# Optimization experiments

Hardware: AMD Instinct MI355X
Metric: run time of the kernel (lower is better)

## Reference

```python
"""One layer of a hybrid autoregressive decoder trunk (parallel gated branches).

Inputs:
  x : (BATCH, SEQ, D_MODEL) residual stream
  p : (DEPTH, BATCH, SEQ, PLE_DIM) per-layer input embeddings
  plus per-layer weights stacked along a leading DEPTH axis.
Output: (BATCH, SEQ, D_MODEL).

Per layer:
  h = RMSNorm(x)
  [q k v | B C u | gate_attn gate_conv] = h @ W_in        (one combined projection)
  y_attn = W_attn_out( StickBreakingAttn(q, k, v) )       (8 heads x 64, strictly causal)
  y_conv = W_conv_out( B * causal_dwconv3( C * u ) )      (512 channels, 8 groups)
  m = sigmoid(gate_attn) * y_attn + sigmoid(gate_conv) * y_conv
  x = x + RMSNorm(m @ W_o)
  x = x + RMSNorm( relu(RMSNorm(x) @ W_up)^2 @ W_down )
  x = x + sigmoid(RMSNorm(x) @ W_pg) * (p[i] @ W_pp)
"""
import jax, jax.numpy as jnp
from jax import lax
import numpy as np

D_MODEL = 1024
BATCH = 4
SEQ = 8192
DEPTH = 1

N_ATTN_HEADS = 8
HEAD_DIM = 64
ATTN_WIDTH = N_ATTN_HEADS * HEAD_DIM
CONV_WIDTH = 512
CONV_K = 3
D_FF = 4 * D_MODEL
PLE_DIM = 256
Q_BLOCK = 128
EPS = 1e-6
SPLIT_SIZES = (ATTN_WIDTH, ATTN_WIDTH, ATTN_WIDTH, CONV_WIDTH, CONV_WIDTH, CONV_WIDTH, D_MODEL, D_MODEL)
SPLIT_POINTS = tuple(int(v) for v in np.cumsum(SPLIT_SIZES)[:-1])
D_IN = sum(SPLIT_SIZES)


def rms_norm(x, g):
    xf = x.astype(jnp.float32)
    var = jnp.mean(xf * xf, axis=-1, keepdims=True)
    return (xf * lax.rsqrt(var + EPS) * g.astype(jnp.float32)).astype(x.dtype)


def stick_breaking_attention(q, k, v):
    b, h, s, dh = q.shape
    nblk = s // Q_BLOCK
    scale = dh ** -0.5
    kf = k.astype(jnp.float32)
    vf = v.astype(jnp.float32)
    q_blocks = q.reshape(b, h, nblk, Q_BLOCK, dh).transpose(2, 0, 1, 3, 4)
    key_pos = jnp.arange(s, dtype=jnp.int32)
    starts = jnp.arange(nblk, dtype=jnp.int32) * Q_BLOCK

    def block(args):
        qb, start = args
        z = jnp.einsum('bhqd,bhkd->bhqk', qb.astype(jnp.float32), kf) * scale
        q_pos = start + jnp.arange(Q_BLOCK, dtype=jnp.int32)
        causal = key_pos[None, :] < q_pos[:, None]
        log_beta = jax.nn.log_sigmoid(z)
        log_keep = jnp.where(causal, log_beta - z, 0.0)
        between = lax.cumsum(log_keep, axis=3, reverse=True) - log_keep
        w = jnp.where(causal, jnp.exp(log_beta + between), 0.0)
        return jnp.einsum('bhqk,bhkd->bhqd', w, vf)

    out = lax.map(block, (q_blocks, starts))
    return out.transpose(1, 2, 0, 3, 4).reshape(b, h, s, dh).astype(q.dtype)


def causal_depthwise_conv(u, w):
    c = u.shape[-1]
    return lax.conv_general_dilated(
        u, w[:, None, :].astype(u.dtype), window_strides=(1,),
        padding=((CONV_K - 1, 0),), dimension_numbers=('NWC', 'WIO', 'NWC'),
        feature_group_count=c)


def setup_inputs(seed: int = 0) -> dict:
    key = jax.random.key(seed)
    ks = jax.random.split(key, 20)
    f32 = jnp.float32

    def nrm(k, shape, fan_in):
        return jax.random.normal(k, shape, f32) * (fan_in ** -0.5)

    def gain(k, shape):
        return jnp.ones(shape, f32) + 0.05 * jax.random.normal(k, shape, f32)

    return {
        'x': jax.random.normal(ks[0], (BATCH, SEQ, D_MODEL), f32),
        'p': jax.random.normal(ks[1], (DEPTH, BATCH, SEQ, PLE_DIM), f32),
        'g_pre_mix': gain(ks[2], (DEPTH, D_MODEL)),
        'w_in': nrm(ks[3], (DEPTH, D_MODEL, D_IN), D_MODEL),
        'b_gate': 0.1 * jax.random.normal(ks[4], (DEPTH, 2 * D_MODEL), f32),
        'w_conv': nrm(ks[5], (DEPTH, CONV_K, CONV_WIDTH), CONV_K),
        'w_attn_out': nrm(ks[6], (DEPTH, ATTN_WIDTH, D_MODEL), ATTN_WIDTH),
        'w_conv_out': nrm(ks[7], (DEPTH, CONV_WIDTH, D_MODEL), CONV_WIDTH),
        'w_o': nrm(ks[8], (DEPTH, D_MODEL, D_MODEL), D_MODEL),
        'g_post_mix': gain(ks[9], (DEPTH, D_MODEL)),
        'g_pre_mlp': gain(ks[10], (DEPTH, D_MODEL)),
        'w_up': nrm(ks[11], (DEPTH, D_MODEL, D_FF), D_MODEL),
        'w_down': nrm(ks[12], (DEPTH, D_FF, D_MODEL), D_FF),
        'g_post_mlp': gain(ks[13], (DEPTH, D_MODEL)),
        'g_ple': gain(ks[14], (DEPTH, D_MODEL)),
        'w_ple_gate': nrm(ks[15], (DEPTH, D_MODEL, D_MODEL), D_MODEL),
        'w_ple_proj': nrm(ks[16], (DEPTH, PLE_DIM, D_MODEL), PLE_DIM),
    }


def reference(x, p, g_pre_mix, w_in, b_gate, w_conv, w_attn_out, w_conv_out, w_o,
              g_post_mix, g_pre_mlp, w_up, w_down, g_post_mlp, g_ple, w_ple_gate, w_ple_proj):
    bsz, seq, _ = x.shape
    for i in range(DEPTH):
        h = rms_norm(x, g_pre_mix[i])
        proj = h @ w_in[i]
        q, k, v, cb, cc, cu, ga, gc = jnp.split(proj, SPLIT_POINTS, axis=-1)

        def heads(t):
            return t.reshape(bsz, seq, N_ATTN_HEADS, HEAD_DIM).transpose(0, 2, 1, 3)

        o = stick_breaking_attention(heads(q), heads(k), heads(v))
        o = o.transpose(0, 2, 1, 3).reshape(bsz, seq, ATTN_WIDTH)
        y_attn = o @ w_attn_out[i]

        y_conv = (cb * causal_depthwise_conv(cc * cu, w_conv[i])) @ w_conv_out[i]

        gates = jax.nn.sigmoid(jnp.concatenate([ga, gc], axis=-1) + b_gate[i])
        gate_attn, gate_conv = jnp.split(gates, 2, axis=-1)
        mixed = (gate_attn * y_attn + gate_conv * y_conv) @ w_o[i]
        x = x + rms_norm(mixed, g_post_mix[i])

        h = rms_norm(x, g_pre_mlp[i])
        f = jnp.square(jax.nn.relu(h @ w_up[i])) @ w_down[i]
        x = x + rms_norm(f, g_post_mlp[i])

        ple_gate = jax.nn.sigmoid(rms_norm(x, g_ple[i]) @ w_ple_gate[i])
        x = x + ple_gate * (p[i] @ w_ple_proj[i])
    return x
```

## Files before the change

kernel.hip:

```cpp
#include <hip/hip_runtime.h>
#include <hip/hip_cooperative_groups.h>
#include <cstdio>
#include <cstdint>
namespace cg = cooperative_groups;
namespace pg8 {
#define PG8_LAS __attribute__((address_space(3)))
typedef unsigned short bf16_t;
typedef short bf16x8 __attribute__((ext_vector_type(8)));
typedef float f32x4 __attribute__((ext_vector_type(4)));
typedef unsigned u32x4 __attribute__((ext_vector_type(4)));
constexpr int BM = 256, BK = 64, HALF = 128, HTB = HALF * BK * 2  , STAGE_BYTES = 8 * HTB, NXCD = 8, WGM = 8;

__host__ __device__ __forceinline__ int lds_byte(int r, int c) { const int st = (r >> 4) * 2 + (c >> 5), rr = r & 15, cc = c & 31, ob = rr * 64 + cc * 2; return st * 1024 + (ob ^ (((ob >> 9) & 1) << 5)); }
__host__ __device__ __forceinline__ void stage_rc(int b, int& R, int& C) { const int st = b / 1024, sb = b % 1024, swz = sb ^ (((sb >> 9) & 1) << 5); R = (st >> 1) * 16 + swz / 64; C = (st & 1) * 32 + (swz % 64) / 2; }
__host__ __device__ __forceinline__ int perm32(int rho) { const int n = rho >> 4, i = rho & 15; return 8 * (i >> 2) + 4 * n + (i & 3); }

struct Unit { int pm, pn; };
struct Gemm { const bf16_t* A; const bf16_t* Bt; int M, N, K; };

struct StaticOrder {
    int nM, nN, nwg, G, c;
    __host__ __device__ void init(int M, int N, int G_, int c_) { nM = M / BM; nN = N / BM; nwg = nM * nN; G = G_; c = c_; }
    __host__ __device__ bool next(int i, Unit& u) const {
        const long L = (long)i * G + c; if (L >= nwg) return false;
        int wgid = (int)L; { const int q = nwg / NXCD, r = nwg % NXCD, xcd = wgid % NXCD, off = wgid / NXCD; wgid = (xcd < r ? xcd * (q + 1) : r * (q + 1) + (xcd - r) * q) + off; }
        const int nig = WGM * nN, gid = wgid / nig, fm = gid * WGM, gsz = (nM - fm) < WGM ? (nM - fm) : WGM;
        u.pm = fm + ((wgid % nig) % gsz); u.pn = (wgid % nig) / gsz; return true;
    }
    __device__ __forceinline__ void a_ready(const Unit&) const {}
    __device__ __forceinline__ void done(const Unit&) const {}
};

__device__ __forceinline__ unsigned cvt_pk_bf16(float lo, float hi) { unsigned r; asm volatile("v_cvt_pk_bf16_f32 %0, %1, %2" : "=v"(r) : "v"(lo), "v"(hi)); return r; }
typedef float f32x2 __attribute__((ext_vector_type(2)));
typedef __bf16 bf16x2_t __attribute__((ext_vector_type(2)));
__device__ __forceinline__ unsigned pk_bf16(float lo, float hi) { f32x2 v = {lo, hi}; bf16x2_t b = __builtin_convertvector(v, bf16x2_t); return __builtin_bit_cast(unsigned, b); }
__device__ __forceinline__ float bf_lo(unsigned w) { return __uint_as_float(w << 16); }
__device__ __forceinline__ float bf_hi(unsigned w) { return __uint_as_float(w & 0xffff0000u); }
__device__ __forceinline__ float sigmoidf_fast(float x) { return __builtin_amdgcn_rcpf(1.0f + __builtin_amdgcn_exp2f(-1.4426950408889634f * x)); }
__device__ __forceinline__ u32x4 pack8(const f32x4 a, const f32x4 b) { u32x4 w; w.x = pk_bf16(a[0], a[1]); w.y = pk_bf16(a[2], a[3]); w.z = pk_bf16(b[0], b[1]); w.w = pk_bf16(b[2], b[3]); return w; }
__device__ __forceinline__ void unpack8(const u32x4 w, f32x4& a, f32x4& b) { a = (f32x4){bf_lo(w.x), bf_hi(w.x), bf_lo(w.y), bf_hi(w.y)}; b = (f32x4){bf_lo(w.z), bf_hi(w.z), bf_lo(w.w), bf_hi(w.w)}; }

template <class F> struct EpiTile8 {
    static constexpr bool PERM = true, AFTER_DRAIN = false;
    F f;
    __device__ __forceinline__ void operator()(const f32x4 (&acc)[2][2][4][2], const Unit& u, int wr, int wc, int fr, int fq) const {
        const int row0 = u.pm * BM + wr * 64 + fr, col0 = u.pn * BM + wc * 32 + 8 * fq;
#pragma unroll
        for (int ai = 0; ai < 2; ++ai)
#pragma unroll
            for (int m = 0; m < 4; ++m)
#pragma unroll
                for (int bj = 0; bj < 2; ++bj) f(row0 + ai * HALF + m * 16, col0 + bj * HALF, u.pn, acc[ai][bj][m][0], acc[ai][bj][m][1]);
    }
};
struct FProj { bf16_t* O; const float* bgate;
    __device__ __forceinline__ void operator()(int row, int col, int pn, f32x4 v0, f32x4 v1) const {
        if (pn >= 12) { const f32x4 b0 = *(const f32x4*)(bgate + col - 3072), b1 = *(const f32x4*)(bgate + col - 3072 + 4);
#pragma unroll
            for (int i = 0; i < 4; ++i) { v0[i] = sigmoidf_fast(v0[i] + b0[i]); v1[i] = sigmoidf_fast(v1[i] + b1[i]); } }
        *(u32x4*)(O + (size_t)row * 5120 + col) = pack8(v0, v1); } };
struct FMixA { bf16_t* MB; const bf16_t* G;
    __device__ __forceinline__ void operator()(int row, int col, int, f32x4 v0, f32x4 v1) const {
        f32x4 g0, g1; unpack8(*(const u32x4*)(G + (size_t)row * 5120 + col), g0, g1);
        *(u32x4*)(MB + (size_t)row * 1024 + col) = pack8(v0 * g0, v1 * g1); } };
struct FMixC { bf16_t* MB; const bf16_t* G;
    __device__ __forceinline__ void operator()(int row, int col, int, f32x4 v0, f32x4 v1) const {
        f32x4 g0, g1, m0, m1; unpack8(*(const u32x4*)(G + (size_t)row * 5120 + col), g0, g1); unpack8(*(const u32x4*)(MB + (size_t)row * 1024 + col), m0, m1);
        *(u32x4*)(MB + (size_t)row * 1024 + col) = pack8(m0 + v0 * g0, m1 + v1 * g1); } };
template <int ACT  > struct FStore { bf16_t* O; int ldc;
    __device__ __forceinline__ void operator()(int row, int col, int, f32x4 v0, f32x4 v1) const {
        if (ACT == 1) {
#pragma unroll
            for (int i = 0; i < 4; ++i) { const float a = fmaxf(v0[i], 0.f), b = fmaxf(v1[i], 0.f); v0[i] = a * a; v1[i] = b * b; } }
        if (ACT == 2) {
#pragma unroll
            for (int i = 0; i < 4; ++i) { v0[i] = sigmoidf_fast(v0[i]); v1[i] = sigmoidf_fast(v1[i]); } }
        *(u32x4*)(O + (size_t)row * ldc + col) = pack8(v0, v1); } };
struct FFinal { float* out; const bf16_t* GB;
    __device__ __forceinline__ void operator()(int row, int col, int, f32x4 v0, f32x4 v1) const {
        f32x4 g0, g1; unpack8(*(const u32x4*)(GB + (size_t)row * 1024 + col), g0, g1);
        float* p = out + (size_t)row * 1024 + col; const f32x4 x0 = *(const f32x4*)p, x1 = *(const f32x4*)(p + 4);
        *(f32x4*)p = x0 + g0 * v0; *(f32x4*)(p + 4) = x1 + g1 * v1; } };

template <class Epi, class Sched, bool ALIGN_EPI = false, bool SP2 = false>
__device__ __forceinline__ void gemm_phase(PG8_LAS unsigned char* lds, const Gemm g, const Sched& S, const Epi& E) {
    const int tid = threadIdx.x, wid = __builtin_amdgcn_readfirstlane(tid >> 6), lane = tid & 63, wr = wid >> 2, wc = wid & 3, fr = lane & 15, fq = lane >> 4;
    const int K = g.K, nt = K / BK;
    unsigned voffA[2], voffB[2];
#pragma unroll
    for (int i = 0; i < 2; ++i) { int R, C; stage_rc(tid * 16 + i * 8192, R, C); const int Rb = Epi::PERM ? ((R & ~31) + perm32(R & 31)) : R;
        voffA[i] = (unsigned)(R * K + C) * 2u; voffB[i] = (unsigned)(Rb * K + C) * 2u; }
    const size_t kstep = (size_t)(BK * 2);
    const size_t hstep = (size_t)HALF * K * 2;
    const size_t tstep = 2 * hstep;
    const unsigned ldsw = (unsigned)wid * 1024u;
    const int aoff = lds_byte(wr * 64 + fr, fq * 8), boff = lds_byte(wc * 32 + fr, fq * 8);
#define PG8_SA(b, h) (((b) * 2 + (h)) * HTB)
#define PG8_SB(b, h) ((4 + (b) * 2 + (h)) * HTB)
#define PG8_STAGE(bufoff, gbase, voff) do { _Pragma("unroll") for (int _i = 0; _i < 2; ++_i) \
        __builtin_amdgcn_global_load_lds((const unsigned*)((const char*)(gbase) + (voff)[_i]), (PG8_LAS unsigned*)(lds + (bufoff) + ldsw + _i * 8192), 16, 0, 0); } while (0)
#define PG8_LDA(dst, b, h) do { _Pragma("unroll") for (int m = 0; m < 4; ++m) _Pragma("unroll") for (int k = 0; k < 2; ++k) dst[m][k] = *(const PG8_LAS bf16x8*)(lds + PG8_SA(b, h) + aoff + m * 2048 + k * 1024); } while (0)
#define PG8_LDB(dst, b, h) do { _Pragma("unroll") for (int n = 0; n < 2; ++n) _Pragma("unroll") for (int k = 0; k < 2; ++k) dst[n][k] = *(const PG8_LAS bf16x8*)(lds + PG8_SB(b, h) + boff + n * 2048 + k * 1024); } while (0)
#define PG8_MMA(ai, bj, At, Bt) do { __builtin_amdgcn_s_setprio(1); _Pragma("unroll") for (int m = 0; m < 4; ++m) _Pragma("unroll") for (int n = 0; n < 2; ++n) _Pragma("unroll") for (int k = 0; k < 2; ++k) \
        acc[ai][bj][m][n] = __builtin_amdgcn_mfma_f32_16x16x32_bf16(Bt[n][k], At[m][k], acc[ai][bj][m][n], 0, 0, 0); __builtin_amdgcn_s_setprio(0); } while (0)
#define PG8_WAIT_V(n) asm volatile("s_waitcnt vmcnt(" #n ")" ::: "memory")
#define PG8_WAIT_L(n) asm volatile("s_waitcnt lgkmcnt(" #n ")" ::: "memory")
#define PG8_BAR __builtin_amdgcn_s_barrier()
#define PG8_SCHED __builtin_amdgcn_sched_barrier(0)
    Unit cur, nxt; int ui = 0;
    if (!S.next(0, cur)) return;
    f32x4 acc[2][2][4][2];
#pragma unroll
    for (int a = 0; a < 2; ++a)
#pragma unroll
        for (int b = 0; b < 2; ++b)
#pragma unroll
            for (int m = 0; m < 4; ++m)
#pragma unroll
                for (int n = 0; n < 2; ++n) acc[a][b][m][n] = (f32x4){0.f, 0.f, 0.f, 0.f};
    bf16x8 At[4][2], B0[2][2], B1[2][2];
    const char* cA = (const char*)g.A + (size_t)cur.pm * tstep; const char* cB = (const char*)g.Bt + (size_t)cur.pn * tstep;
    S.a_ready(cur);
    if constexpr (SP2) {
        PG8_STAGE(PG8_SB(0, 0), cB, voffB); PG8_STAGE(PG8_SB(0, 1), cB + hstep, voffB); PG8_STAGE(PG8_SA(0, 0), cA, voffA); PG8_STAGE(PG8_SA(0, 1), cA + hstep, voffA);
        if (wr == 1) PG8_BAR;
        PG8_WAIT_V(2); PG8_BAR;
        PG8_STAGE(PG8_SB(1, 0), cB + kstep, voffB); PG8_STAGE(PG8_SA(1, 0), cA + kstep, voffA); PG8_STAGE(PG8_SB(1, 1), cB + hstep + kstep, voffB);
        PG8_WAIT_V(6); PG8_BAR;
    } else {
        PG8_STAGE(PG8_SB(0, 0), cB, voffB); PG8_STAGE(PG8_SA(0, 0), cA, voffA); PG8_STAGE(PG8_SB(0, 1), cB + hstep, voffB); PG8_STAGE(PG8_SA(0, 1), cA + hstep, voffA);
        if (wr == 1) PG8_BAR;
        PG8_WAIT_V(4); PG8_BAR;
        PG8_STAGE(PG8_SB(1, 0), cB + kstep, voffB); PG8_STAGE(PG8_SA(1, 0), cA + kstep, voffA); PG8_STAGE(PG8_SB(1, 1), cB + hstep + kstep, voffB);
        PG8_WAIT_V(6); PG8_BAR;
    }
    for (;;) {
        const bool has_next = S.next(ui + 1, nxt);
        const char* nA = has_next ? (const char*)g.A + (size_t)nxt.pm * tstep : cA; const char* nB = has_next ? (const char*)g.Bt + (size_t)nxt.pn * tstep : cB;
        for (int t = 0; t < nt; t += 2) {
            const bool last = (t == nt - 2);
            const char* a1 = cA + (size_t)(t + 1) * kstep;
            const char* a2 = last ? nA : cA + (size_t)(t + 2) * kstep; const char* b2 = last ? nB : cB + (size_t)(t + 2) * kstep;
            const char* a3 = a2 + kstep; const char* b3 = b2 + kstep;
            if (last && has_next) S.a_ready(nxt);
            if constexpr (SP2) {
            PG8_LDB(B0, 0, 0); PG8_LDB(B1, 0, 1); PG8_SCHED; PG8_LDA(At, 0, 0); PG8_STAGE(PG8_SA(1, 1), a1 + hstep, voffA);
            PG8_WAIT_V(8); PG8_WAIT_L(0); PG8_BAR; PG8_MMA(0, 0, At, B0); PG8_MMA(0, 1, At, B1); PG8_BAR; PG8_SCHED;
            PG8_LDA(At, 0, 1); PG8_STAGE(PG8_SB(0, 0), b2, voffB); PG8_STAGE(PG8_SB(0, 1), b2 + hstep, voffB); PG8_STAGE(PG8_SA(0, 0), a2, voffA);
            PG8_WAIT_V(8); PG8_WAIT_L(0); PG8_BAR; PG8_MMA(1, 0, At, B0); PG8_MMA(1, 1, At, B1); PG8_BAR; PG8_SCHED;
            PG8_LDB(B0, 1, 0); PG8_LDB(B1, 1, 1); PG8_SCHED; PG8_LDA(At, 1, 0); PG8_STAGE(PG8_SA(0, 1), a2 + hstep, voffA);
            PG8_WAIT_V(8); PG8_WAIT_L(0); PG8_BAR; PG8_MMA(0, 0, At, B0); PG8_MMA(0, 1, At, B1); PG8_BAR; PG8_SCHED;
            PG8_LDA(At, 1, 1); PG8_STAGE(PG8_SB(1, 0), b3, voffB); PG8_STAGE(PG8_SB(1, 1), b3 + hstep, voffB); PG8_STAGE(PG8_SA(1, 0), a3, voffA);
            PG8_WAIT_V(8); PG8_WAIT_L(0); PG8_BAR; PG8_MMA(1, 0, At, B0); PG8_MMA(1, 1, At, B1); PG8_BAR; PG8_SCHED;
            } else {
            PG8_LDB(B0, 0, 0); PG8_SCHED; PG8_LDA(At, 0, 0); PG8_STAGE(PG8_SA(1, 1), a1 + hstep, voffA);
            PG8_WAIT_L(8); PG8_BAR; PG8_WAIT_L(0); PG8_MMA(0, 0, At, B0); PG8_BAR; PG8_SCHED;
            PG8_LDB(B1, 0, 1); PG8_STAGE(PG8_SB(0, 0), b2, voffB);
            PG8_BAR; PG8_WAIT_L(0); PG8_MMA(0, 1, At, B1); PG8_BAR;
            PG8_LDA(At, 0, 1); PG8_STAGE(PG8_SA(0, 0), a2, voffA);
            PG8_BAR; PG8_WAIT_L(0); PG8_MMA(1, 0, At, B0); PG8_BAR; PG8_SCHED;
            PG8_STAGE(PG8_SB(0, 1), b2 + hstep, voffB);
            PG8_WAIT_V(6); PG8_BAR; PG8_MMA(1, 1, At, B1); PG8_BAR;
            PG8_LDB(B0, 1, 0); PG8_SCHED; PG8_LDA(At, 1, 0); PG8_STAGE(PG8_SA(0, 1), a2 + hstep, voffA);
            PG8_WAIT_L(8); PG8_BAR; PG8_WAIT_L(0); PG8_MMA(0, 0, At, B0); PG8_BAR; PG8_SCHED;
            PG8_LDB(B1, 1, 1); PG8_STAGE(PG8_SB(1, 0), b3, voffB);
            PG8_BAR; PG8_WAIT_L(0); PG8_MMA(0, 1, At, B1); PG8_BAR;
            PG8_LDA(At, 1, 1); PG8_STAGE(PG8_SA(1, 0), a3, voffA);
            PG8_BAR; PG8_WAIT_L(0); PG8_MMA(1, 0, At, B0); PG8_BAR; PG8_SCHED;
            PG8_STAGE(PG8_SB(1, 1), b3 + hstep, voffB);
            PG8_WAIT_V(6); PG8_BAR; PG8_MMA(1, 1, At, B1); PG8_BAR;
            }
        }
        if constexpr (ALIGN_EPI) { if (wr == 0) PG8_BAR; }
        if constexpr (!Epi::AFTER_DRAIN) { E(acc, cur, wr, wc, fr, fq); S.done(cur); }
        if (!has_next) break;
#pragma unroll
        for (int a = 0; a < 2; ++a)
#pragma unroll
            for (int b = 0; b < 2; ++b)
#pragma unroll
                for (int m = 0; m < 4; ++m)
#pragma unroll
                    for (int n = 0; n < 2; ++n) acc[a][b][m][n] = (f32x4){0.f, 0.f, 0.f, 0.f};
        cur = nxt; cA = nA; cB = nB; ++ui;
        if constexpr (ALIGN_EPI) { if (wr == 1) PG8_BAR; }
    }
    PG8_WAIT_V(0);
    if constexpr (!ALIGN_EPI) { if (wr == 0) PG8_BAR; }
    PG8_BAR;
    if constexpr (Epi::AFTER_DRAIN) { E.fused(acc, cur, wr, wc, fr, fq, lds, wid, lane); S.done(cur); }
#undef PG8_SA
#undef PG8_SB
#undef PG8_STAGE
#undef PG8_LDA
#undef PG8_LDB
#undef PG8_MMA
#undef PG8_WAIT_V
#undef PG8_WAIT_L
#undef PG8_BAR
#undef PG8_SCHED
}
}

constexpr int NWAVES = 8;
constexpr int BATCH = 4, SEQ = 8192, D = 1024, M = BATCH * SEQ, DIN = 5120, FF = 4096, PLE = 256, AW = 512, NH = 8, HD = 64;
constexpr float EPS = 1e-6f;
constexpr int C_Q = 0, C_K = 512, C_V = 1024, C_CB = 1536, C_CC = 2048, C_CU = 2560, C_GA = 3072, C_GC = 4096;
constexpr size_t MiB = 1u << 20;
constexpr size_t WS_WIN = 1 * MiB, WS_WA = 11 * MiB, WS_WC = 12 * MiB, WS_WO = 13 * MiB, WS_WUP = 15 * MiB, WS_WDN = 23 * MiB, WS_WPG = 31 * MiB, WS_WPP = 33 * MiB;
constexpr size_t WS_R1 = 34 * MiB;
constexpr size_t WS_R2 = 98 * MiB;
constexpr size_t WS_R3 = 162 * MiB;
constexpr size_t WS_PB = 482 * MiB;
constexpr size_t WS_END = 498 * MiB;
constexpr int RING_BYTES = 131072, LDS_BYTES = 147456;

#define GAS __attribute__((address_space(1)))
#define LAS __attribute__((address_space(3)))
typedef unsigned short bf16;
typedef unsigned v4u __attribute__((ext_vector_type(4)));
typedef unsigned v2u __attribute__((ext_vector_type(2)));
typedef float f32x4 __attribute__((ext_vector_type(4)));
typedef float f32x16 __attribute__((ext_vector_type(16)));
typedef short bf16x8 __attribute__((ext_vector_type(8)));
using pg8::pk_bf16; using pg8::bf_lo; using pg8::bf_hi;
#define LDS_WAIT() asm volatile("s_waitcnt lgkmcnt(0)" ::: "memory")

#define XB_TMO      128
#define XB_XCNT(j)  (256  + 64 * (j))
#define XB_XSUB(j)  (1280 + 64 * (j))
#define XB_XGEN(j)  (2304 + 64 * (j))
#define XB_TOP      3328
#define XB_TOPGEN   3392
#define XCD_BAR_WORDS 3456
#define XB_SPIN_CAP (1u << 18)

__device__ __forceinline__ unsigned xb_ld(unsigned* p)              { return __hip_atomic_load(p, __ATOMIC_RELAXED, __HIP_MEMORY_SCOPE_AGENT); }
__device__ __forceinline__ unsigned xb_add(unsigned* p, unsigned v) { return __hip_atomic_fetch_add(p, v, __ATOMIC_RELAXED, __HIP_MEMORY_SCOPE_AGENT); }
__device__ __forceinline__ unsigned xb_xcc_id() { return (unsigned)__builtin_amdgcn_s_getreg((3 << 11) | 20) & 0xFu; }
#define XB_SPIN(cond, bar) do { unsigned _sp = 0; while (cond) { __builtin_amdgcn_s_sleep(1); \
    if ((++_sp & 255u) == 0u) { if (xb_ld(&(bar)[XB_TMO])) break; if (_sp > XB_SPIN_CAP) { atomicAdd(&(bar)[XB_TMO], 1u); break; } } } } while (0)

struct XcdBarrier {
    unsigned* bar; unsigned x;
    volatile LAS unsigned* st;
};

__device__ __forceinline__ XcdBarrier xcd_barrier_post(unsigned* bar, volatile LAS unsigned* st) {
    XcdBarrier b; b.bar = bar; b.x = xb_xcc_id(); b.st = st;
    if (threadIdx.x == 0) (void)xb_add(&bar[XB_XCNT(b.x)], 1u);
    return b;
}
__device__ __forceinline__ void xcd_barrier_complete(unsigned* bar, unsigned x, unsigned& nloc, unsigned& nx) {
    const unsigned G = gridDim.x * gridDim.y * gridDim.z;
    unsigned sum, cnt, mine, sp = 0u;
    for (;;) {
        sum = 0u; cnt = 0u; mine = 0u;
#pragma unroll
        for (unsigned j = 0; j < 16; ++j) { const unsigned c = xb_ld(&bar[XB_XCNT(j)]); sum += c; cnt += (c > 0u) ? 1u : 0u; mine = (j == x) ? c : mine; }
        if (sum == G) break;
        __builtin_amdgcn_s_sleep(1);
        if ((++sp & 255u) == 0u) { if (xb_ld(&bar[XB_TMO])) break; if (sp > XB_SPIN_CAP) { atomicAdd(&bar[XB_TMO], 1u); break; } }
    }
    nloc = mine > 0u ? mine : 1u; nx = cnt > 0u ? cnt : 1u;
}

__device__ __forceinline__ void xcd_barrier(const XcdBarrier& b) {
    asm volatile("s_waitcnt vmcnt(0)" ::: "memory");
    __syncthreads();
    if (threadIdx.x == 0) {
        unsigned* bar = b.bar;
        __builtin_amdgcn_s_waitcnt(0);
        unsigned nloc = b.st[0], nx = b.st[1];
        if (nloc == 0u) { xcd_barrier_complete(bar, b.x, nloc, nx); b.st[0] = nloc; b.st[1] = nx; }
        const unsigned old = xb_add(&bar[XB_XSUB(b.x)], 1u);
        const unsigned gen = old / nloc;
        if (old + 1u == (gen + 1u) * nloc) {
            __builtin_amdgcn_fence(__ATOMIC_RELEASE, "agent");
            asm volatile("s_waitcnt vmcnt(0)" ::: "memory");
            const unsigned og = xb_add(&bar[XB_TOP], 1u);
            const unsigned tg = og / nx;
            if (og + 1u == (tg + 1u) * nx) xb_add(&bar[XB_TOPGEN], 1u);
            else XB_SPIN(xb_ld(&bar[XB_TOPGEN]) == tg, bar);
            __builtin_amdgcn_fence(__ATOMIC_ACQUIRE, "agent");
            xb_add(&bar[XB_XGEN(b.x)], 1u);
            asm volatile("s_waitcnt vmcnt(0)" ::: "memory");
        } else {
            XB_SPIN(xb_ld(&bar[XB_XGEN(b.x)]) == gen, bar);
            __builtin_amdgcn_fence(__ATOMIC_ACQUIRE, "agent");
            asm volatile("s_waitcnt vmcnt(0)" ::: "memory");
        }
    }
    __syncthreads();
}


__device__ __forceinline__ float wave_sum(float v) {
#pragma unroll
    for (int o = 1; o < 64; o <<= 1) v += __shfl_xor(v, o);
    return v;
}
__device__ __forceinline__ void p0_transpose_item(const float* W, int K, int N, bf16* WT, LAS float* scr, int item, int lane) {
    const int nblk = N / 32, kb = item / nblk, nb = item % nblk, k0 = 64 * kb, n0 = 32 * nb;
#pragma unroll 8
    for (int i = 0; i < 32; ++i) { const int kk = 2 * i + (lane >> 5); scr[kk * 33 + (lane & 31)] = W[(size_t)(k0 + kk) * N + n0 + (lane & 31)]; }
    LDS_WAIT(); asm volatile("" ::: "memory");
    const int c = lane & 7;
#pragma unroll
    for (int j = 0; j < 4; ++j) { const int n = (lane >> 3) + 8 * j; const LAS float* s = scr + (8 * c) * 33 + n;
        v4u o; o.x = pk_bf16(s[0 * 33], s[1 * 33]); o.y = pk_bf16(s[2 * 33], s[3 * 33]); o.z = pk_bf16(s[4 * 33], s[5 * 33]); o.w = pk_bf16(s[6 * 33], s[7 * 33]);
        *(v4u*)(WT + (size_t)(n0 + n) * K + k0 + 8 * c) = o; }
    LDS_WAIT(); asm volatile("" ::: "memory");
}
__device__ __forceinline__ void rms_row_to_bf16(const float* xrow, const float* g, bf16* orow, int lane) {
    const f32x4* xr = (const f32x4*)xrow + lane; const f32x4* gr = (const f32x4*)g + lane;
    f32x4 v[4]; float s = 0.f;
#pragma unroll
    for (int j = 0; j < 4; ++j) { v[j] = xr[64 * j]; s += (v[j].x * v[j].x + v[j].y * v[j].y) + (v[j].z * v[j].z + v[j].w * v[j].w); }
    const float rstd = 1.0f / sqrtf(wave_sum(s) * (1.f / D) + EPS);
    v2u* o8 = (v2u*)orow + lane;
#pragma unroll
    for (int j = 0; j < 4; ++j) { const f32x4 gg = gr[64 * j]; v2u w; w.x = pk_bf16(v[j].x * rstd * gg.x, v[j].y * rstd * gg.y); w.y = pk_bf16(v[j].z * rstd * gg.z, v[j].w * rstd * gg.w); o8[64 * j] = w; }
}
__device__ __forceinline__ void res_norm_row(const bf16* yrow, const float* base, float* out, const float* g1, const float* g2, bf16* xn, int lane) {
    const v2u* yr = (const v2u*)yrow + lane; const f32x4* br = (const f32x4*)base + lane; const f32x4* g1r = (const f32x4*)g1 + lane; const f32x4* g2r = (const f32x4*)g2 + lane;
    f32x4 y[4], x[4]; float s = 0.f;
#pragma unroll
    for (int j = 0; j < 4; ++j) { const v2u w = yr[64 * j]; y[j] = (f32x4){bf_lo(w.x), bf_hi(w.x), bf_lo(w.y), bf_hi(w.y)}; x[j] = br[64 * j];
        s += (y[j].x * y[j].x + y[j].y * y[j].y) + (y[j].z * y[j].z + y[j].w * y[j].w); }
    const float rstd = 1.0f / sqrtf(wave_sum(s) * (1.f / D) + EPS);
    float s2 = 0.f;
#pragma unroll
    for (int j = 0; j < 4; ++j) { const f32x4 gg = g1r[64 * j]; x[j] = x[j] + y[j] * rstd * gg; s2 += (x[j].x * x[j].x + x[j].y * x[j].y) + (x[j].z * x[j].z + x[j].w * x[j].w); }
    f32x4* orow = (f32x4*)out + lane;
#pragma unroll
    for (int j = 0; j < 4; ++j) orow[64 * j] = x[j];
    const float rstd2 = 1.0f / sqrtf(wave_sum(s2) * (1.f / D) + EPS);
    v2u* o8 = (v2u*)xn + lane;
#pragma unroll
    for (int j = 0; j < 4; ++j) { const f32x4 gg = g2r[64 * j]; v2u w; w.x = pk_bf16(x[j].x * rstd2 * gg.x, x[j].y * rstd2 * gg.y); w.y = pk_bf16(x[j].z * rstd2 * gg.z, x[j].w * rstd2 * gg.w); o8[64 * j] = w; }
}

#define MFMA32(a, b, c) __builtin_amdgcn_mfma_f32_32x32x16_bf16((a), (b), (c), 0, 0, 0)
__device__ __forceinline__ void attn_unit(const bf16* __restrict__ PROJ, bf16* __restrict__ O, int b, int h, int qt, int lane) {
    const int r = lane & 31, hh = lane >> 5;
    const size_t rowbase = (size_t)b * SEQ;
    const int t0 = qt * 32;
    const bf16* qp = PROJ + (rowbase + t0 + r) * DIN + C_Q + h * HD + 8 * hh;
    bf16x8 qf[4];
#pragma unroll
    for (int ds = 0; ds < 4; ++ds) qf[ds] = *(const bf16x8*)(qp + 16 * ds);
    f32x16 o0, o1;
#pragma unroll
    for (int i = 0; i < 16; ++i) { o0[i] = 0.f; o1[i] = 0.f; }
    float A = 0.f;
    const float L2E = 1.4426950408889634f, LN2 = 0.6931471805599453f;
    for (int kb = qt; kb >= 0; --kb) {
        const int k0 = kb * 32;
        const bf16* kp = PROJ + (rowbase + k0 + r) * DIN + C_K + h * HD + 8 * hh;
        bf16x8 kf[4];
#pragma unroll
        for (int ds = 0; ds < 4; ++ds) kf[ds] = *(const bf16x8*)(kp + 16 * ds);
        const bf16* vp = PROJ + (rowbase + k0 + 4 * hh) * DIN + C_V + h * HD + r;
        bf16x8 va[2][2];
#pragma unroll
        for (int s = 0; s < 2; ++s)
#pragma unroll
            for (int dh = 0; dh < 2; ++dh)
#pragma unroll
                for (int j = 0; j < 8; ++j) va[s][dh][j] = (short)vp[(size_t)(16 * s + 8 * (j >> 2) + (j & 3)) * DIN + 32 * dh];
        f32x16 st;
#pragma unroll
        for (int i = 0; i < 16; ++i) st[i] = 0.f;
#pragma unroll
        for (int ds = 0; ds < 4; ++ds) st = MFMA32(kf[ds], qf[ds], st);
        const bool diag = (kb == qt);
        float lk[16], lb[16];
#pragma unroll
        for (int i = 0; i < 16; ++i) {
            const float z = st[i] * 0.125f;
            const float e = __builtin_amdgcn_exp2f(-fabsf(z) * L2E);
            const float l = __builtin_amdgcn_logf(1.0f + e) * LN2;
            lb[i] = fminf(z, 0.f) - l;
            lk[i] = -fmaxf(z, 0.f) - l;
            if (diag) { const int kk = (i & 3) + 8 * (i >> 2) + 4 * hh; if (!(kk < r)) { lk[i] = 0.f; lb[i] = -INFINITY; } }
        }
        float within[16], c[4], cp[4];
#pragma unroll
        for (int g = 0; g < 4; ++g) { const float s3 = lk[4 * g + 3], s2 = s3 + lk[4 * g + 2], s1 = s2 + lk[4 * g + 1]; c[g] = s1 + lk[4 * g];
            within[4 * g + 3] = 0.f; within[4 * g + 2] = s3; within[4 * g + 1] = s2; within[4 * g] = s1; }
#pragma unroll
        for (int g = 0; g < 4; ++g) cp[g] = __shfl_xor(c[g], 32);
        const float T0 = c[0] + cp[0], T1 = c[1] + cp[1], T2 = c[2] + cp[2], T3 = c[3] + cp[3];
        float suf[4]; suf[3] = 0.f; suf[2] = T3; suf[1] = T3 + T2; suf[0] = suf[1] + T1;
        const float total = suf[0] + T0;
        float w[16];
#pragma unroll
        for (int g = 0; g < 4; ++g) { const float base = A + suf[g] + (hh == 0 ? cp[g] : 0.f);
#pragma unroll
            for (int i = 0; i < 4; ++i) w[4 * g + i] = __builtin_amdgcn_exp2f((lb[4 * g + i] + (base + within[4 * g + i])) * L2E); }
        v4u p0, p1;
        p0.x = pk_bf16(w[0], w[1]); p0.y = pk_bf16(w[2], w[3]); p0.z = pk_bf16(w[4], w[5]); p0.w = pk_bf16(w[6], w[7]);
        p1.x = pk_bf16(w[8], w[9]); p1.y = pk_bf16(w[10], w[11]); p1.z = pk_bf16(w[12], w[13]); p1.w = pk_bf16(w[14], w[15]);
        const bf16x8 x0 = __builtin_bit_cast(bf16x8, p0), x1 = __builtin_bit_cast(bf16x8, p1);
        o0 = MFMA32(va[0][0], x0, o0); o0 = MFMA32(va[1][0], x1, o0);
        o1 = MFMA32(va[0][1], x0, o1); o1 = MFMA32(va[1][1], x1, o1);
        A += total;
        if (__builtin_amdgcn_ballot_w64(A > -88.0f) == 0ull) break;
    }
    bf16* op = O + (rowbase + t0 + r) * AW + h * HD + 4 * hh;
#pragma unroll
    for (int g = 0; g < 4; ++g) {
        v2u a; a.x = pk_bf16(o0[4 * g], o0[4 * g + 1]); a.y = pk_bf16(o0[4 * g + 2], o0[4 * g + 3]); *(v2u*)(op + 8 * g) = a;
        v2u c2; c2.x = pk_bf16(o1[4 * g], o1[4 * g + 1]); c2.y = pk_bf16(o1[4 * g + 2], o1[4 * g + 3]); *(v2u*)(op + 32 + 8 * g) = c2;
    }
}
__device__ __forceinline__ void conv_item(const bf16* __restrict__ PROJ, const float* __restrict__ wconv, bf16* __restrict__ CM, int it) {
    const int cgp = it & 63, run = it >> 6, c0 = cgp * 8; const int t_start = run * 16; const bool first = (t_start % SEQ) == 0;
    f32x4 w0a = *(const f32x4*)(wconv + c0), w0b = *(const f32x4*)(wconv + c0 + 4), w1a = *(const f32x4*)(wconv + AW + c0), w1b = *(const f32x4*)(wconv + AW + c0 + 4),
          w2a = *(const f32x4*)(wconv + 2 * AW + c0), w2b = *(const f32x4*)(wconv + 2 * AW + c0 + 4);
    f32x4 m2a = {0.f, 0.f, 0.f, 0.f}, m2b = m2a, m1a = m2a, m1b = m2a;
    if (!first) {
        f32x4 a0, a1, b0, b1;
        pg8::unpack8(*(const v4u*)(PROJ + (size_t)(t_start - 2) * DIN + C_CC + c0), a0, a1); pg8::unpack8(*(const v4u*)(PROJ + (size_t)(t_start - 2) * DIN + C_CU + c0), b0, b1); m2a = a0 * b0; m2b = a1 * b1;
        pg8::unpack8(*(const v4u*)(PROJ + (size_t)(t_start - 1) * DIN + C_CC + c0), a0, a1); pg8::unpack8(*(const v4u*)(PROJ + (size_t)(t_start - 1) * DIN + C_CU + c0), b0, b1); m1a = a0 * b0; m1b = a1 * b1;
    }
#pragma unroll 4
    for (int t = 0; t < 16; ++t) {
        const bf16* rowp = PROJ + (size_t)(t_start + t) * DIN + c0;
        f32x4 a0, a1, b0, b1, g0, g1;
        pg8::unpack8(*(const v4u*)(rowp + C_CC), a0, a1); pg8::unpack8(*(const v4u*)(rowp + C_CU), b0, b1); pg8::unpack8(*(const v4u*)(rowp + C_CB), g0, g1);
        const f32x4 ma = a0 * b0, mb = a1 * b1;
        const f32x4 ra = g0 * (w0a * m2a + w1a * m1a + w2a * ma), rb = g1 * (w0b * m2b + w1b * m1b + w2b * mb);
        *(v4u*)(CM + (size_t)(t_start + t) * AW + c0) = pg8::pack8(ra, rb);
        m2a = m1a; m2b = m1b; m1a = ma; m1b = mb;
    }
}

struct Args { const float* in[17]; float* out; unsigned char* ws; int ph_lo, ph_hi; };
__global__ void __launch_bounds__(NWAVES * 64, 2) fwd_megakernel(Args args) {
    extern __shared__ __attribute__((aligned(16))) unsigned char lds_raw[];
    LAS unsigned char* lds = (LAS unsigned char*)lds_raw;
    cg::grid_group grid = cg::this_grid();
    const int tid = threadIdx.x, lane = tid & 63, wave = __builtin_amdgcn_readfirstlane(tid >> 6);
    const int G = gridDim.x, bx = blockIdx.x;
    const int gw = bx * NWAVES + wave, NGW = G * NWAVES;
    unsigned char* ws = args.ws;
    const float* x = args.in[0]; const float* p = args.in[1]; const float* g_pre_mix = args.in[2]; const float* w_in = args.in[3]; const float* b_gate = args.in[4];
    const float* w_conv = args.in[5]; const float* w_attn_out = args.in[6]; const float* w_conv_out = args.in[7]; const float* w_o = args.in[8]; const float* g_post_mix = args.in[9];
    const float* g_pre_mlp = args.in[10]; const float* w_up = args.in[11]; const float* w_down = args.in[12]; const float* g_post_mlp = args.in[13]; const float* g_ple = args.in[14];
    const float* w_ple_gate = args.in[15]; const float* w_ple_proj = args.in[16];
    float* out = args.out;
    bf16* Win_t = (bf16*)(ws + WS_WIN); bf16* Wa_t = (bf16*)(ws + WS_WA); bf16* Wc_t = (bf16*)(ws + WS_WC); bf16* Wo_t = (bf16*)(ws + WS_WO);
    bf16* Wup_t = (bf16*)(ws + WS_WUP); bf16* Wdn_t = (bf16*)(ws + WS_WDN); bf16* Wpg_t = (bf16*)(ws + WS_WPG); bf16* Wpp_t = (bf16*)(ws + WS_WPP);
    bf16* R1 = (bf16*)(ws + WS_R1); bf16* R2 = (bf16*)(ws + WS_R2); bf16* R3 = (bf16*)(ws + WS_R3); bf16* PB = (bf16*)(ws + WS_PB);
    bf16* XN = R1; bf16* MB = R1; bf16* Y6 = R1; bf16* GB = R1;
    bf16* OB = R2; bf16* CM = R2 + (size_t)M * AW; bf16* XN2 = R2; bf16* XN3 = R2;
    bf16* PROJ = R3; bf16* Y4 = R3; bf16* HB = R3;
    const int lo = args.ph_lo, hi = args.ph_hi;
    volatile LAS unsigned* bst = (volatile LAS unsigned*)(lds + RING_BYTES + 384);
    if (tid < 2) bst[tid] = 0u;
    __syncthreads();
    if (lo < 0) grid.sync();
    XcdBarrier bar; bar.bar = (unsigned*)ws; bar.x = 0; bar.st = bst;
    if (hi - lo > 1) bar = xcd_barrier_post((unsigned*)ws, bst);
#ifndef PROBE_DUP_MASK
#define PROBE_DUP_MASK 0
#endif
#ifndef PROBE_DUP_SYNC
#define PROBE_DUP_SYNC 0
#endif
#define IN(k) (lo <= (k) && (k) < hi)
#define REP(k) for (int rep_ = 0; rep_ < (((PROBE_DUP_MASK >> (k)) & 1) ? 2 : 1); ++rep_)
#define SEAM(k) do { if (IN(k) && IN((k) + 1)) { xcd_barrier(bar); if (PROBE_DUP_SYNC) xcd_barrier(bar); } } while (0)

    if (IN(0)) REP(0) {
        LAS float* scr = (LAS float*)(lds + wave * 16384);
        constexpr int I_IN = (D / 64) * (DIN / 32), I_A = (AW / 64) * (D / 32), I_O = (D / 64) * (D / 32), I_UP = (D / 64) * (FF / 32), I_DN = (FF / 64) * (D / 32), I_PP = (PLE / 64) * (D / 32);
        constexpr int NITEMS = I_IN + 2 * I_A + 2 * I_O + I_UP + I_DN + I_PP;
        for (int it = gw; it < NITEMS; it += NGW) {
            int r = it;
            if (r < I_IN) { p0_transpose_item(w_in, D, DIN, Win_t, scr, r, lane); continue; } r -= I_IN;
            if (r < I_A) { p0_transpose_item(w_attn_out, AW, D, Wa_t, scr, r, lane); continue; } r -= I_A;
            if (r < I_A) { p0_transpose_item(w_conv_out, AW, D, Wc_t, scr, r, lane); continue; } r -= I_A;
            if (r < I_O) { p0_transpose_item(w_o, D, D, Wo_t, scr, r, lane); continue; } r -= I_O;
            if (r < I_UP) { p0_transpose_item(w_up, D, FF, Wup_t, scr, r, lane); continue; } r -= I_UP;
            if (r < I_DN) { p0_transpose_item(w_down, FF, D, Wdn_t, scr, r, lane); continue; } r -= I_DN;
            if (r < I_O) { p0_transpose_item(w_ple_gate, D, D, Wpg_t, scr, r, lane); continue; } r -= I_O;
            p0_transpose_item(w_ple_proj, PLE, D, Wpp_t, scr, r, lane);
        }
        for (int m = gw; m < M; m += NGW) rms_row_to_bf16(x + (size_t)m * D, g_pre_mix, XN + (size_t)m * D, lane);
        for (int i = bx * (NWAVES * 64) + tid; i < M * PLE / 8; i += G * NWAVES * 64) {
            const f32x4 a = *(const f32x4*)(p + (size_t)i * 8), b2 = *(const f32x4*)(p + (size_t)i * 8 + 4);
            *(v4u*)(PB + (size_t)i * 8) = pg8::pack8(a, b2);
        }
        __syncthreads();
    }
    SEAM(0);
    if (IN(1)) REP(1) {
        pg8::Gemm g{XN, Win_t, M, DIN, D}; pg8::StaticOrder S; S.init(M, DIN, G, bx);
        pg8::EpiTile8<pg8::FProj> E{{PROJ, b_gate}};
        pg8::gemm_phase<pg8::EpiTile8<pg8::FProj>, pg8::StaticOrder, true, true>(lds, g, S, E);
    }
    SEAM(1);
    if (IN(2)) REP(2) {
        constexpr int NQT = SEQ / 32, NUNITS = BATCH * NH * NQT;
        for (int u = gw; u < NUNITS; u += NGW) { const int qt = u % NQT, bh = u / NQT; attn_unit(PROJ, OB, bh / NH, bh % NH, qt, lane); }
        for (int it = bx * (NWAVES * 64) + tid; it < (M / 16) * 64; it += G * NWAVES * 64) conv_item(PROJ, w_conv, CM, it);
        __syncthreads();
    }
    SEAM(2);
    if (IN(3)) REP(3) {
        { pg8::Gemm g{OB, Wa_t, M, D, AW}; pg8::StaticOrder S; S.init(M, D, G, bx);
          pg8::EpiTile8<pg8::FMixA> E{{MB, PROJ + C_GA}};
          pg8::gemm_phase<pg8::EpiTile8<pg8::FMixA>, pg8::StaticOrder, true, true>(lds, g, S, E); }
        { pg8::Gemm g{CM, Wc_t, M, D, AW}; pg8::StaticOrder S; S.init(M, D, G, bx);
          pg8::EpiTile8<pg8::FMixC> E{{MB, PROJ + C_GC}};
          pg8::gemm_phase<pg8::EpiTile8<pg8::FMixC>, pg8::StaticOrder, true, true>(lds, g, S, E); }
    }
    SEAM(3);
    if (IN(4)) REP(4) {
        pg8::Gemm g{MB, Wo_t, M, D, D}; pg8::StaticOrder S; S.init(M, D, G, bx);
        pg8::EpiTile8<pg8::FStore<0>> E{{Y4, D}};
        pg8::gemm_phase<pg8::EpiTile8<pg8::FStore<0>>, pg8::StaticOrder, true, true>(lds, g, S, E);
    }
    SEAM(4);
    if (IN(5)) REP(5) {
        for (int m = gw; m < M; m += NGW) res_norm_row(Y4 + (size_t)m * D, x + (size_t)m * D, out + (size_t)m * D, g_post_mix, g_pre_mlp, XN2 + (size_t)m * D, lane);
        __syncthreads();
    }
    SEAM(5);
    if (IN(6)) REP(6) {
        pg8::Gemm g{XN2, Wup_t, M, FF, D}; pg8::StaticOrder S; S.init(M, FF, G, bx);
        pg8::EpiTile8<pg8::FStore<1>> E{{HB, FF}};
        pg8::gemm_phase<pg8::EpiTile8<pg8::FStore<1>>, pg8::StaticOrder, true, true>(lds, g, S, E);
    }
    SEAM(6);
    if (IN(7)) REP(7) {
        pg8::Gemm g{HB, Wdn_t, M, D, FF}; pg8::StaticOrder S; S.init(M, D, G, bx);
        pg8::EpiTile8<pg8::FStore<0>> E{{Y6, D}};
        pg8::gemm_phase<pg8::EpiTile8<pg8::FStore<0>>, pg8::StaticOrder, true, true>(lds, g, S, E);
    }
    SEAM(7);
    if (IN(8)) REP(8) {
        for (int m = gw; m < M; m += NGW) res_norm_row(Y6 + (size_t)m * D, out + (size_t)m * D, out + (size_t)m * D, g_post_mlp, g_ple, XN3 + (size_t)m * D, lane);
        __syncthreads();
    }
    SEAM(8);
    if (IN(9)) REP(9) {
        { pg8::Gemm g{XN3, Wpg_t, M, D, D}; pg8::StaticOrder S; S.init(M, D, G, bx);
          pg8::EpiTile8<pg8::FStore<2>> E{{GB, D}};
          pg8::gemm_phase<pg8::EpiTile8<pg8::FStore<2>>, pg8::StaticOrder, true, true>(lds, g, S, E); }
        { pg8::Gemm g{PB, Wpp_t, M, D, PLE}; pg8::StaticOrder S; S.init(M, D, G, bx);
          pg8::EpiTile8<pg8::FFinal> E{{out, GB}};
          pg8::gemm_phase<pg8::EpiTile8<pg8::FFinal>, pg8::StaticOrder, true, true>(lds, g, S, E); }
    }
#undef IN
#undef SEAM
}

#ifndef MK_N_LAUNCHES
#define MK_N_LAUNCHES 1
#endif
constexpr int N_PHASES = 10;
extern "C" void kernel_launch(void* const* d_in, const int* in_sizes, int n_in, void* d_out, int out_size, void* d_ws, size_t ws_size, hipStream_t stream) {
    static int grid = 0;
    if (grid == 0) {
        if (n_in != 17 || in_sizes[0] != M * D || out_size != M * D || ws_size < WS_END) { fprintf(stderr, "kernel_launch: unexpected shapes (n_in %d, in0 %d, out %d, ws %zu)\n", n_in, n_in > 0 ? in_sizes[0] : -1, out_size, ws_size); grid = -1; return; }
        int dev = 0, cus = 0, per_cu = 0;
        hipGetDevice(&dev); hipDeviceGetAttribute(&cus, hipDeviceAttributeMultiprocessorCount, dev);
        if (hipFuncSetAttribute((const void*)fwd_megakernel, hipFuncAttributeMaxDynamicSharedMemorySize, LDS_BYTES) != hipSuccess) { fprintf(stderr, "kernel_launch: hipFuncSetAttribute failed\n"); grid = -1; return; }
        if (hipOccupancyMaxActiveBlocksPerMultiprocessor(&per_cu, (const void*)fwd_megakernel, NWAVES * 64, LDS_BYTES) != hipSuccess || per_cu < 1) { fprintf(stderr, "kernel_launch: occupancy query says %d\n", per_cu); per_cu = 1; }
        (void)hipGetLastError();
        grid = cus * per_cu;
        fprintf(stderr, "kernel_launch: grid %d (cus %d x %d)\n", grid, cus, per_cu);
    }
    if (grid < 0) return;
    Args a{};
    for (int i = 0; i < 17; ++i) a.in[i] = (const float*)d_in[i];
    a.out = (float*)d_out; a.ws = (unsigned char*)d_ws;
#if MK_N_LAUNCHES == 1
    a.ph_lo = 0; a.ph_hi = N_PHASES;
    if (hipMemsetAsync(d_ws, 0, 65536, stream) != hipSuccess) { fprintf(stderr, "kernel_launch: memset failed\n"); return; }
    void* kargs[] = {&a};
    hipError_t e = hipLaunchCooperativeKernel((const void*)fwd_megakernel, dim3(grid), dim3(NWAVES * 64), kargs, LDS_BYTES, stream);
    if (e != hipSuccess) fprintf(stderr, "cooperative launch failed: %s (grid %d)\n", hipGetErrorString(e), grid);
#else
    for (int ph = 0; ph < N_PHASES; ++ph) { a.ph_lo = ph; a.ph_hi = ph + 1; hipLaunchKernelGGL(fwd_megakernel, dim3(grid), dim3(NWAVES * 64), LDS_BYTES, stream, a); }
#endif
}
```

Measured before the change: 1.424 ms.

## Fuse residual RMSNorm phases into W_o and W_down GEMM epilogues via cross-tile row sums

The two standalone residual-plus-RMSNorm row phases, and their grid seams, are removed. Their work moves into the epilogues of the W_o and W_down GEMMs. Each 256x256 output tile computes partial row sums of squares and publishes them to a workspace buffer. It then spins on a per-row-panel atomic counter until all four column tiles of that panel have contributed, and applies the norm, the residual add and the next pre-norm in place. This drops the Y4/Y6 round-trips through memory and two grid-wide syncs. In exchange it adds inter-workgroup spin-waits, which depend on the tiles of one panel being co-resident and are guarded only by a spin timeout, plus a larger workspace memset.

```diff
diff --git a/kernel.hip b/kernel.hip
--- a/kernel.hip
+++ b/kernel.hip
@@ -82,6 +82,89 @@
         f32x4 g0, g1; unpack8(*(const u32x4*)(GB + (size_t)row * 1024 + col), g0, g1);
         float* p = out + (size_t)row * 1024 + col; const f32x4 x0 = *(const f32x4*)p, x1 = *(const f32x4*)(p + 4);
         *(f32x4*)p = x0 + g0 * v0; *(f32x4*)(p + 4) = x1 + g1 * v1; } };
+
+struct PanelRms {
+    unsigned* xbuf;
+    unsigned* cnt;
+    float eps;
+    __device__ __forceinline__ void run(const f32x4 (&v)[2][2][4][2], const Unit& u, int wr, int wc, int fr, int fq, PG8_LAS unsigned char* tb, int wid, int lane) const {
+        PG8_LAS float* P = (PG8_LAS float*)tb;
+        PG8_LAS float* S = (PG8_LAS float*)(tb + 4096);
+#pragma unroll
+        for (int ai = 0; ai < 2; ++ai)
+#pragma unroll
+            for (int m = 0; m < 4; ++m) {
+                float s = 0.f;
+#pragma unroll
+                for (int bj = 0; bj < 2; ++bj)
+#pragma unroll
+                    for (int n = 0; n < 2; ++n) { const f32x4 x = v[ai][bj][m][n]; s += (x[0] * x[0] + x[1] * x[1]) + (x[2] * x[2] + x[3] * x[3]); }
+                s += __shfl_xor(s, 16); s += __shfl_xor(s, 32);
+                if (fq == 0) P[(ai * HALF + wr * 64 + m * 16 + fr) * 4 + wc] = s;
+            }
+        asm volatile("s_waitcnt lgkmcnt(0)" ::: "memory"); __builtin_amdgcn_s_barrier(); asm volatile("" ::: "memory");
+        const int row = wid * 32 + (lane & 31);
+        if (lane < 32) {
+            const f32x4 a = *(const PG8_LAS f32x4*)(P + row * 4);
+            __hip_atomic_store(xbuf + ((size_t)(u.pm * BM + row) * 4 + u.pn), __float_as_uint((a[0] + a[1]) + (a[2] + a[3])), __ATOMIC_RELAXED, __HIP_MEMORY_SCOPE_AGENT);
+        }
+        asm volatile("s_waitcnt vmcnt(0)" ::: "memory");
+        if (lane == 0) __hip_atomic_fetch_add(cnt + 64 * u.pm, 1u, __ATOMIC_RELAXED, __HIP_MEMORY_SCOPE_AGENT);
+        if (wid == 0) {
+            unsigned sp = 0;
+            while ((unsigned)__builtin_amdgcn_readfirstlane(__hip_atomic_load(cnt + 64 * u.pm, __ATOMIC_RELAXED, __HIP_MEMORY_SCOPE_AGENT)) < 32u) { __builtin_amdgcn_s_sleep(2); if (++sp > (1u << 22)) break; }
+            __builtin_amdgcn_fence(__ATOMIC_ACQUIRE, "agent");
+        }
+        asm volatile("s_waitcnt vmcnt(0) lgkmcnt(0)" ::: "memory"); __builtin_amdgcn_s_barrier(); asm volatile("" ::: "memory");
+        if (lane < 32) {
+            const unsigned* slot = xbuf + (size_t)(u.pm * BM + row) * 4; float t = 0.f;
+#pragma unroll
+            for (int k = 0; k < 4; ++k) t += __uint_as_float(__hip_atomic_load(slot + k, __ATOMIC_RELAXED, __HIP_MEMORY_SCOPE_AGENT));
+            S[row] = 1.0f / sqrtf(t * (1.0f / 1024.0f) + eps);
+        }
+        asm volatile("s_waitcnt lgkmcnt(0)" ::: "memory"); __builtin_amdgcn_s_barrier(); asm volatile("" ::: "memory");
+    }
+};
+struct EpiRmsResRms {
+    static constexpr bool PERM = true, AFTER_DRAIN = false;
+    const float* base; float* out; bf16_t* xn; const float* g1; const float* g2; PanelRms st1, st2; PG8_LAS unsigned char* tb;
+    __device__ __forceinline__ void operator()(f32x4 (&acc)[2][2][4][2], const Unit& u, int wr, int wc, int fr, int fq) const {
+        const int wid = wr * 4 + wc, lane = fq * 16 + fr;
+        const PG8_LAS float* S = (const PG8_LAS float*)(tb + 4096);
+        const int col0 = u.pn * BM + wc * 32 + 8 * fq;
+        st1.run(acc, u, wr, wc, fr, fq, tb, wid, lane);
+        {
+            f32x4 gv[2][2];
+#pragma unroll
+            for (int bj = 0; bj < 2; ++bj) { gv[bj][0] = *(const f32x4*)(g1 + col0 + bj * HALF); gv[bj][1] = *(const f32x4*)(g1 + col0 + bj * HALF + 4); }
+#pragma unroll
+            for (int ai = 0; ai < 2; ++ai)
+#pragma unroll
+                for (int m = 0; m < 4; ++m) { const int r = ai * HALF + wr * 64 + m * 16 + fr; const float rs = S[r]; const float* bp = base + (size_t)(u.pm * BM + r) * 1024 + col0;
+#pragma unroll
+                    for (int bj = 0; bj < 2; ++bj)
+#pragma unroll
+                        for (int n = 0; n < 2; ++n) { const f32x4 bs = *(const f32x4*)(bp + bj * HALF + 4 * n); acc[ai][bj][m][n] = bs + acc[ai][bj][m][n] * rs * gv[bj][n]; }
+                    asm volatile("" : "+v"(acc[ai][0][m][0]), "+v"(acc[ai][0][m][1]), "+v"(acc[ai][1][m][0]), "+v"(acc[ai][1][m][1]));
+                    if (m & 1) asm volatile("" ::: "memory"); }
+        }
+        st2.run(acc, u, wr, wc, fr, fq, tb, wid, lane);
+        {
+            f32x4 gv[2][2];
+#pragma unroll
+            for (int bj = 0; bj < 2; ++bj) { gv[bj][0] = *(const f32x4*)(g2 + col0 + bj * HALF); gv[bj][1] = *(const f32x4*)(g2 + col0 + bj * HALF + 4); }
+#pragma unroll
+            for (int ai = 0; ai < 2; ++ai)
+#pragma unroll
+                for (int m = 0; m < 4; ++m) { const int r = ai * HALF + wr * 64 + m * 16 + fr; const float rs = S[r]; const size_t off = (size_t)(u.pm * BM + r) * 1024 + col0;
+#pragma unroll
+                    for (int bj = 0; bj < 2; ++bj) { const f32x4 a = acc[ai][bj][m][0], b = acc[ai][bj][m][1];
+                        *(f32x4*)(out + off + bj * HALF) = a; *(f32x4*)(out + off + bj * HALF + 4) = b;
+                        *(u32x4*)(xn + off + bj * HALF) = pack8(a * rs * gv[bj][0], b * rs * gv[bj][1]); }
+                    asm volatile("" ::: "memory"); }
+        }
+    }
+};
 
 template <class Epi, class Sched, bool ALIGN_EPI = false, bool SP2 = false>
 __device__ __forceinline__ void gemm_phase(PG8_LAS unsigned char* lds, const Gemm g, const Sched& S, const Epi& E) {
@@ -213,7 +296,9 @@
 constexpr size_t WS_R2 = 98 * MiB;
 constexpr size_t WS_R3 = 162 * MiB;
 constexpr size_t WS_PB = 482 * MiB;
-constexpr size_t WS_END = 498 * MiB;
+constexpr size_t WS_XB = 500 * MiB;
+constexpr size_t WS_END = 504 * MiB;
+constexpr size_t WS_CNT = 65536;
 constexpr int RING_BYTES = 131072, LDS_BYTES = 147456;
 
 #define GAS __attribute__((address_space(1)))
@@ -522,15 +607,11 @@
     SEAM(3);
     if (IN(4)) REP(4) {
         pg8::Gemm g{MB, Wo_t, M, D, D}; pg8::StaticOrder S; S.init(M, D, G, bx);
-        pg8::EpiTile8<pg8::FStore<0>> E{{Y4, D}};
-        pg8::gemm_phase<pg8::EpiTile8<pg8::FStore<0>>, pg8::StaticOrder, true, true>(lds, g, S, E);
+        pg8::PanelRms s1{(unsigned*)(ws + WS_XB), (unsigned*)(ws + WS_CNT), EPS}, s2{(unsigned*)(ws + WS_XB + 512 * 1024), (unsigned*)(ws + WS_CNT + 32768), EPS};
+        pg8::EpiRmsResRms E{x, out, XN2, g_post_mix, g_pre_mlp, s1, s2, lds + RING_BYTES + 1024};
+        pg8::gemm_phase<pg8::EpiRmsResRms, pg8::StaticOrder, true, true>(lds, g, S, E);
     }
     SEAM(4);
-    if (IN(5)) REP(5) {
-        for (int m = gw; m < M; m += NGW) res_norm_row(Y4 + (size_t)m * D, x + (size_t)m * D, out + (size_t)m * D, g_post_mix, g_pre_mlp, XN2 + (size_t)m * D, lane);
-        __syncthreads();
-    }
-    SEAM(5);
     if (IN(6)) REP(6) {
         pg8::Gemm g{XN2, Wup_t, M, FF, D}; pg8::StaticOrder S; S.init(M, FF, G, bx);
         pg8::EpiTile8<pg8::FStore<1>> E{{HB, FF}};
@@ -539,15 +620,11 @@
     SEAM(6);
     if (IN(7)) REP(7) {
         pg8::Gemm g{HB, Wdn_t, M, D, FF}; pg8::StaticOrder S; S.init(M, D, G, bx);
-        pg8::EpiTile8<pg8::FStore<0>> E{{Y6, D}};
-        pg8::gemm_phase<pg8::EpiTile8<pg8::FStore<0>>, pg8::StaticOrder, true, true>(lds, g, S, E);
+        pg8::PanelRms s1{(unsigned*)(ws + WS_XB + 2 * 512 * 1024), (unsigned*)(ws + WS_CNT + 2 * 32768), EPS}, s2{(unsigned*)(ws + WS_XB + 3 * 512 * 1024), (unsigned*)(ws + WS_CNT + 3 * 32768), EPS};
+        pg8::EpiRmsResRms E{out, out, XN3, g_post_mlp, g_ple, s1, s2, lds + RING_BYTES + 1024};
+        pg8::gemm_phase<pg8::EpiRmsResRms, pg8::StaticOrder, true, true>(lds, g, S, E);
     }
     SEAM(7);
-    if (IN(8)) REP(8) {
-        for (int m = gw; m < M; m += NGW) res_norm_row(Y6 + (size_t)m * D, out + (size_t)m * D, out + (size_t)m * D, g_post_mlp, g_ple, XN3 + (size_t)m * D, lane);
-        __syncthreads();
-    }
-    SEAM(8);
     if (IN(9)) REP(9) {
         { pg8::Gemm g{XN3, Wpg_t, M, D, D}; pg8::StaticOrder S; S.init(M, D, G, bx);
           pg8::EpiTile8<pg8::FStore<2>> E{{GB, D}};
@@ -582,7 +659,7 @@
     a.out = (float*)d_out; a.ws = (unsigned char*)d_ws;
 #if MK_N_LAUNCHES == 1
     a.ph_lo = 0; a.ph_hi = N_PHASES;
-    if (hipMemsetAsync(d_ws, 0, 65536, stream) != hipSuccess) { fprintf(stderr, "kernel_launch: memset failed\n"); return; }
+    if (hipMemsetAsync(d_ws, 0, 262144, stream) != hipSuccess) { fprintf(stderr, "kernel_launch: memset failed\n"); return; }
     void* kargs[] = {&a};
     hipError_t e = hipLaunchCooperativeKernel((const void*)fwd_megakernel, dim3(grid), dim3(NWAVES * 64), kargs, LDS_BYTES, stream);
     if (e != hipSuccess) fprintf(stderr, "cooperative launch failed: %s (grid %d)\n", hipGetErrorString(e), grid);
```

Result: faster. 1.390 ms (-2.4%).
